# Performance work log

Measured on AMD Instinct MI355X. Metric: run time of the kernel, lower is better.

The kernel has to match this reference:

```python
import math
import jax, jax.numpy as jnp
from jax import lax
import numpy as np

D_MODEL = 2048
BATCH = 4
SEQ = 2048
DEPTH = 1
DEC_BATCH = 128
DEC_SEQ = 8

N_META = 16
SSD_HEADS = 32
SSD_HEAD_DIM = 64
SSD_D_INNER = SSD_HEADS * SSD_HEAD_DIM
SSD_GROUPS = 2
SSD_STATE = 128
SSD_CONV = 4
SSD_CONV_DIM = SSD_D_INNER + 2 * SSD_GROUPS * SSD_STATE
ML_HEADS = 8
ML_QK_DIM = 128
ML_V_DIM = 256
ML_D_INNER = ML_HEADS * ML_V_DIM
MIX_WIDTH = SSD_D_INNER + ML_D_INNER
D_FF = 5632
FFN_CONV = 3
CHUNK = 128
EPS = 1e-6

IN_SIZES = [SSD_D_INNER,
            SSD_CONV_DIM,
            SSD_HEADS,
            ML_HEADS * ML_QK_DIM,
            ML_HEADS * ML_QK_DIM,
            ML_D_INNER,
            ML_HEADS,
            ML_HEADS,
            ML_D_INNER]
IN_COLS = int(sum(IN_SIZES))
IN_SPLITS = [int(s) for s in np.cumsum(IN_SIZES)[:-1]]


def rmsnorm(x, w):
    xf = x.astype(jnp.float32)
    r = lax.rsqrt(jnp.mean(xf * xf, axis=-1, keepdims=True) + EPS)
    return (xf * r).astype(x.dtype) * w


def causal_dwconv(x, buf, w, b):
    K = w.shape[0]
    T = x.shape[1]
    xp = jnp.concatenate([buf.astype(x.dtype), x], axis=1)
    y = b
    for j in range(K):
        y = y + xp[:, j:j + T] * w[j]
    return y, xp[:, xp.shape[1] - (K - 1):]


def to_chunks(a, L):
    Bsz, T = a.shape[0], a.shape[1]
    return jnp.moveaxis(a.reshape(Bsz, T // L, L, *a.shape[2:]), 1, 0)


def from_chunks(a):
    a = jnp.moveaxis(a, 0, 1)
    return a.reshape(a.shape[0], a.shape[1] * a.shape[2], *a.shape[3:])


def ssd_scan(x, dt, A, Bm, Cm, S0, L):
    Bsz, T, H, P = x.shape
    G, N = Bm.shape[2], Bm.shape[3]
    E = H // G
    f32 = jnp.float32
    xs = to_chunks(x.astype(f32).reshape(Bsz, T, G, E, P), L)
    dts = to_chunks(dt.astype(f32).reshape(Bsz, T, G, E), L)
    Bs = to_chunks(Bm.astype(f32), L)
    Cs = to_chunks(Cm.astype(f32), L)
    Ag = A.astype(f32).reshape(G, E)
    causal = jnp.tril(jnp.ones((L, L), dtype=bool))

    def step(S, inp):
        xc, dtc, Bc, Cc = inp
        cum = jnp.cumsum(dtc * Ag, axis=1)
        seg = cum[:, :, None] - cum[:, None, :]
        decay = jnp.exp(jnp.where(causal[None, :, :, None, None], seg, -jnp.inf))
        CB = jnp.einsum('btgn,bsgn->btsg', Cc, Bc)
        y = jnp.einsum('btsg,btsge,bsge,bsgep->btgep', CB, decay, dtc, xc)
        y = y + jnp.einsum('btgn,bgepn,btge->btgep', Cc, S, jnp.exp(cum))
        tail = jnp.exp(cum[:, -1:] - cum) * dtc
        S = S * jnp.exp(cum[:, -1])[..., None, None] + jnp.einsum('bsgn,bsge,bsgep->bgepn', Bc, tail, xc)
        return S, y

    S, ys = lax.scan(step, S0.astype(f32).reshape(Bsz, G, E, P, N), (xs, dts, Bs, Cs))
    return from_chunks(ys).reshape(Bsz, T, H, P), S.reshape(Bsz, H, P, N)


def mlstm_scan(q, k, v, ig, lf, C0, n0, m0, L):
    f32 = jnp.float32
    qs, ks, vs = (to_chunks(a.astype(f32), L) for a in (q, k, v))
    is_, fs = to_chunks(ig, L), to_chunks(lf, L)
    causal = jnp.tril(jnp.ones((L, L), dtype=bool))

    def step(carry, inp):
        Cp, npv, mp = carry
        qc, kc, vc, ic, fc = inp
        F = jnp.cumsum(fc, axis=1)
        Dm = F[:, :, None] - F[:, None, :] + ic[:, None, :]
        Dm = jnp.where(causal[None, :, :, None], Dm, -jnp.inf)
        inter = F + mp[:, None]
        m_t = jnp.maximum(jnp.max(Dm, axis=2), inter)
        W = jnp.exp(Dm - m_t[:, :, None]) * jnp.einsum('bthd,bshd->btsh', qc, kc)
        wi = jnp.exp(inter - m_t)
        num = jnp.einsum('btsh,bshv->bthv', W, vc) + wi[..., None] * jnp.einsum('bthd,bhdv->bthv', qc, Cp)
        den = jnp.sum(W, axis=2) + wi * jnp.einsum('bthd,bhd->bth', qc, npv)
        h = num / jnp.maximum(jnp.abs(den), jnp.exp(-m_t))[..., None]
        FL = F[:, -1]
        lw = FL[:, None] - F + ic
        m_new = jnp.maximum(FL + mp, jnp.max(lw, axis=1))
        sc = jnp.exp(lw - m_new[:, None])
        dec = jnp.exp(FL + mp - m_new)
        C_new = dec[..., None, None] * Cp + jnp.einsum('bsh,bshd,bshv->bhdv', sc, kc, vc)
        n_new = dec[..., None] * npv + jnp.einsum('bsh,bshd->bhd', sc, kc)
        return (C_new, n_new, m_new), h

    (C, n, m), hs = lax.scan(step, (C0.astype(f32), n0.astype(f32), m0.astype(f32)), (qs, ks, vs, is_, fs))
    return from_chunks(hs), C, n, m


def hybrid_layer(h, seg_lens, states, params):
    conv_buf, S, Cst, nst, mst, ffn_buf = states
    (norm1_w, w_in, ssd_conv_w, ssd_conv_b, ssd_dt_bias, ssd_A_log, ssd_D, ssd_norm_w,
     ml_i_bias, ml_f_bias, ml_norm_w, w_out, norm2_w, w_up, ffn_conv_w, ffn_conv_b, w_down) = params
    Bsz, T, _ = h.shape
    f32 = jnp.float32
    u = rmsnorm(h, norm1_w) @ w_in
    z, xBC, dt_raw, q, k, v, i_raw, f_raw, o_raw = jnp.split(u, IN_SPLITS, axis=-1)
    xBC, conv_new = causal_dwconv(xBC, conv_buf, ssd_conv_w, ssd_conv_b)
    xBC = jax.nn.silu(xBC)
    xs, Bm, Cm = jnp.split(xBC, [SSD_D_INNER, SSD_D_INNER + SSD_GROUPS * SSD_STATE], axis=-1)
    xs = xs.reshape(Bsz, T, SSD_HEADS, SSD_HEAD_DIM)
    Bm = Bm.reshape(Bsz, T, SSD_GROUPS, SSD_STATE)
    Cm = Cm.reshape(Bsz, T, SSD_GROUPS, SSD_STATE)
    dt = jax.nn.softplus(dt_raw.astype(f32) + ssd_dt_bias.astype(f32))
    A = -jnp.exp(ssd_A_log.astype(f32))
    q = q.reshape(Bsz, T, ML_HEADS, ML_QK_DIM)
    k = k.reshape(Bsz, T, ML_HEADS, ML_QK_DIM) * (ML_QK_DIM ** -0.5)
    v = v.reshape(Bsz, T, ML_HEADS, ML_V_DIM)
    ig = i_raw.astype(f32) + ml_i_bias.astype(f32)
    lf = jax.nn.log_sigmoid(f_raw.astype(f32) + ml_f_bias.astype(f32))
    y_ssd_parts, h_ml_parts = [], []
    start = 0
    for Lseg in seg_lens:
        sl = slice(start, start + Lseg)
        L = math.gcd(Lseg, CHUNK)
        y_seg, S = ssd_scan(xs[:, sl], dt[:, sl], A, Bm[:, sl], Cm[:, sl], S, L)
        h_seg, Cst, nst, mst = mlstm_scan(q[:, sl], k[:, sl], v[:, sl], ig[:, sl], lf[:, sl], Cst, nst, mst, L)
        y_ssd_parts.append(y_seg)
        h_ml_parts.append(h_seg)
        start += Lseg
    y_ssd = jnp.concatenate(y_ssd_parts, axis=1)
    y_ssd = (y_ssd + ssd_D.astype(f32)[:, None] * xs.astype(f32)).astype(h.dtype)
    y_ssd = rmsnorm(y_ssd.reshape(Bsz, T, SSD_D_INNER) * jax.nn.silu(z), ssd_norm_w)
    h_ml = jnp.concatenate(h_ml_parts, axis=1).astype(h.dtype)
    h_ml = rmsnorm(h_ml, ml_norm_w.reshape(ML_HEADS, ML_V_DIM)).reshape(Bsz, T, ML_D_INNER)
    y_ml = jax.nn.sigmoid(o_raw) * h_ml
    h = h + jnp.concatenate([y_ssd, y_ml], axis=-1) @ w_out
    up = rmsnorm(h, norm2_w) @ w_up
    up, ffn_new = causal_dwconv(up, ffn_buf, ffn_conv_w, ffn_conv_b)
    gate, val = jnp.split(up, 2, axis=-1)
    h = h + (jax.nn.silu(gate) * val) @ w_down
    new_states = (conv_new, S.astype(conv_new.dtype), Cst, nst, mst, ffn_new)
    return h, new_states


def setup_inputs(seed: int = 0) -> dict:
    key = jax.random.key(seed)
    ks = jax.random.split(key, 32)
    f32 = jnp.float32
    nrm = lambda kk, shape, s: jax.random.normal(kk, shape, f32) * s
    dt0 = jnp.exp(jax.random.uniform(ks[16], (DEPTH, SSD_HEADS), f32, math.log(1e-3), math.log(1e-1)))
    return {
        "x_prompt": nrm(ks[0], (BATCH, SEQ, D_MODEL), 1.0),
        "x_sample": nrm(ks[1], (DEC_BATCH, DEC_SEQ, D_MODEL), 1.0),
        "state_ssd_conv": nrm(ks[2], (DEPTH, DEC_BATCH, SSD_CONV - 1, SSD_CONV_DIM), 1.0),
        "state_ssd": nrm(ks[3], (DEPTH, DEC_BATCH, SSD_HEADS, SSD_HEAD_DIM, SSD_STATE), 0.1),
        "state_mlstm_C": nrm(ks[4], (DEPTH, DEC_BATCH, ML_HEADS, ML_QK_DIM, ML_V_DIM), 0.1),
        "state_mlstm_n": jnp.abs(nrm(ks[5], (DEPTH, DEC_BATCH, ML_HEADS, ML_QK_DIM), 0.5)),
        "state_mlstm_m": nrm(ks[6], (DEPTH, DEC_BATCH, ML_HEADS), 0.5),
        "state_ffn_conv": nrm(ks[7], (DEPTH, DEC_BATCH, FFN_CONV - 1, 2 * D_FF), 1.0),
        "meta_tokens": nrm(ks[8], (N_META, D_MODEL), 1.0),
        "norm1_w": 1.0 + nrm(ks[9], (DEPTH, D_MODEL), 0.02),
        "w_in": nrm(ks[10], (DEPTH, D_MODEL, IN_COLS), D_MODEL ** -0.5),
        "ssd_conv_w": nrm(ks[11], (DEPTH, SSD_CONV, SSD_CONV_DIM), SSD_CONV ** -0.5),
        "ssd_conv_b": nrm(ks[12], (DEPTH, SSD_CONV_DIM), 0.02),
        "ssd_dt_bias": dt0 + jnp.log(-jnp.expm1(-dt0)),
        "ssd_A_log": jnp.log(jax.random.uniform(ks[13], (DEPTH, SSD_HEADS), f32, 1.0, 16.0)),
        "ssd_D": 1.0 + nrm(ks[14], (DEPTH, SSD_HEADS), 0.02),
        "ssd_norm_w": 1.0 + nrm(ks[15], (DEPTH, SSD_D_INNER), 0.02),
        "ml_i_bias": nrm(ks[17], (DEPTH, ML_HEADS), 0.1) - 1.0,
        "ml_f_bias": jax.random.uniform(ks[18], (DEPTH, ML_HEADS), f32, 3.0, 6.0),
        "ml_norm_w": 1.0 + nrm(ks[19], (DEPTH, ML_D_INNER), 0.02),
        "w_out": nrm(ks[20], (DEPTH, MIX_WIDTH, D_MODEL), MIX_WIDTH ** -0.5),
        "norm2_w": 1.0 + nrm(ks[21], (DEPTH, D_MODEL), 0.02),
        "w_up": nrm(ks[22], (DEPTH, D_MODEL, 2 * D_FF), D_MODEL ** -0.5),
        "ffn_conv_w": nrm(ks[23], (DEPTH, FFN_CONV, 2 * D_FF), FFN_CONV ** -0.5),
        "ffn_conv_b": nrm(ks[24], (DEPTH, 2 * D_FF), 0.02),
        "w_down": nrm(ks[25], (DEPTH, D_FF, D_MODEL), D_FF ** -0.5),
        "final_norm_w": 1.0 + nrm(ks[26], (D_MODEL,), 0.02),
# ... rest of the reference not shown
```

## Files before the change

### kernel.hip

```cpp
#include <hip/hip_runtime.h>
#include <hip/hip_cooperative_groups.h>
#include <cstdio>
namespace cg = cooperative_groups;

#define LAS __attribute__((address_space(3)))
typedef unsigned short bf16_t;
typedef short bf16x8 __attribute__((ext_vector_type(8)));
typedef float f32x4 __attribute__((ext_vector_type(4)));
typedef unsigned u32x4 __attribute__((ext_vector_type(4)));
typedef unsigned u32x2 __attribute__((ext_vector_type(2)));

constexpr int DM = 2048, MP = 9472, NVALID = 9280, NOUTROWS = 9216;
constexpr int N1P = 11008, N3 = 11264, DFF = 5632, MIXW = 4096;
constexpr int ROW_SAMPLE = 8192, ROW_META = 9216;
constexpr float EPS = 1e-6f;
constexpr int UC_Z = 0, UC_XBC = 2048, UC_Q = 4640, UC_K = 5664, UC_V = 6688, UC_O = 8752;
constexpr size_t WS_WIN = 0;
constexpr size_t WS_WOUT = WS_WIN + (size_t)N1P * 2048 * 2;
constexpr size_t WS_WUP = WS_WOUT + (size_t)2048 * 4096 * 2;
constexpr size_t WS_WDOWN = WS_WUP + (size_t)N3 * 2048 * 2;
constexpr size_t WS_XN = WS_WDOWN + (size_t)2048 * DFF * 2;
constexpr size_t WS_MIX = WS_XN + (size_t)MP * 2048 * 2;
constexpr size_t WS_ACT = WS_XN;
constexpr size_t WS_U = WS_MIX + (size_t)MP * MIXW * 2;
constexpr size_t WS_UP = WS_U;
constexpr size_t WS_H1 = WS_U + (size_t)MP * N3 * 2;
constexpr size_t WS_A2 = WS_H1 + (size_t)MP * 2048 * 4;
constexpr size_t WS_SF = WS_A2 + (size_t)MP * 2048 * 2;
constexpr size_t WS_SSQ = WS_SF + (size_t)MP * 64 * 4;
constexpr size_t WS_SSQM = WS_SSQ + (size_t)MP * 32 * 4;
constexpr size_t WS_SS2 = WS_SSQM + (size_t)MP * 32 * 4;
constexpr size_t WS_SS3 = WS_SS2 + (size_t)MP * 4;
constexpr size_t WS_END = WS_SS3 + (size_t)MP * 4;
constexpr size_t O_Y = 0;
constexpr size_t O_P_SSDCONV = 18874368, O_P_SSD = 18905088, O_P_MLC = 19953664, O_P_MLN = 21002240, O_P_MLM = 21006336, O_P_FFN = 21006368;
constexpr size_t O_S_SSDCONV = 21096480, O_S_SSD = 22079520, O_S_MLC = 55633952, O_S_MLN = 89188384, O_S_MLM = 89319456, O_S_FFN = 89320480;
constexpr size_t O_END = 92204064;
constexpr int LDS_BYTES = 147456;
constexpr int NPHASE = 9;
#ifndef CHL
#define CHL 64
#endif
constexpr int NCH = 1 + 2048 / CHL;
#ifndef PH_MASK
#define PH_MASK 0x1ff
#endif

struct Params {
    const float* in[27];
    float* out;
    unsigned char* ws;
    int ph_lo, ph_hi;
};

__device__ __forceinline__ unsigned pack2(float lo, float hi) { unsigned r; asm("v_cvt_pk_bf16_f32 %0, %1, %2" : "=v"(r) : "v"(lo), "v"(hi)); return r; }
__device__ __forceinline__ float bf_lo(unsigned u) { return __uint_as_float(u << 16); }
__device__ __forceinline__ float bf_hi(unsigned u) { return __uint_as_float(u & 0xffff0000u); }
__device__ __forceinline__ float bf2f(bf16_t h) { return __uint_as_float((unsigned)h << 16); }
__device__ __forceinline__ float silu_f(float x) { return x / (1.f + __expf(-x)); }
__device__ __forceinline__ float sigm_f(float x) { return 1.f / (1.f + __expf(-x)); }
__device__ __forceinline__ float softplus_f(float x) { return x > 20.f ? x : log1pf(__expf(x)); }
__device__ __forceinline__ float logsig_f(float x) { return fminf(x, 0.f) - log1pf(__expf(-fabsf(x))); }
__device__ __forceinline__ int opaque_tid() { int t = threadIdx.x; asm volatile("" : "+v"(t)); return t; }
__device__ __forceinline__ int opaque_bid() { int t = blockIdx.x; asm volatile("" : "+s"(t)); return t; }
__device__ __forceinline__ int row_of(int b, int pos) { return pos < 16 ? ROW_META + b * 16 + pos : b * 2048 + pos - 16; }
__device__ __forceinline__ float wave_sum(float v) {
    v += __shfl_xor(v, 32); v += __shfl_xor(v, 16); v += __shfl_xor(v, 8); v += __shfl_xor(v, 4); v += __shfl_xor(v, 2); v += __shfl_xor(v, 1); return v;
}
__device__ __forceinline__ const float* resid_row(const Params& p, int row) {
    if (row < ROW_SAMPLE) return p.in[0] + (size_t)row * DM;
    if (row < ROW_META) return p.in[1] + (size_t)(row - ROW_SAMPLE) * DM;
    if (row < NVALID) return p.in[8] + (size_t)((row - ROW_META) & 15) * DM;
    return nullptr;
}

namespace pg8 {
// ... 183 lines not shown
                    u32x4 o; o[0] = pack2(v0[0], v0[1]); o[1] = pack2(v0[2], v0[3]); o[2] = pack2(v1[0], v1[1]); o[3] = pack2(v1[2], v1[3]);
                    *(u32x4*)(rowp + bj * 128) = o;
                }
            }
    }
};
struct Epi4 {
    const float* H1; float* out; float* SS3;
    __device__ __forceinline__ void operator()(const AccT& acc, const pg8::Unit& u, int wr, int wc, int fr, int fq) const {
        const int row0 = u.pm * 256 + wr * 64 + fr, col0 = u.pn * 256 + wc * 32 + 8 * fq;
#pragma unroll
        for (int ai = 0; ai < 2; ++ai)
#pragma unroll
            for (int m = 0; m < 4; ++m) {
                const int row = row0 + ai * 128 + m * 16;
                if (row < NOUTROWS) {
                    float ss = 0.f;
#pragma unroll
                    for (int bj = 0; bj < 2; ++bj) {
                        const f32x4 v0 = acc[ai][bj][m][0] + *(const f32x4*)(H1 + (size_t)row * DM + col0 + bj * 128);
                        const f32x4 v1 = acc[ai][bj][m][1] + *(const f32x4*)(H1 + (size_t)row * DM + col0 + bj * 128 + 4);
                        *(f32x4*)(out + (size_t)row * DM + col0 + bj * 128) = v0; *(f32x4*)(out + (size_t)row * DM + col0 + bj * 128 + 4) = v1;
                        ss += v0[0] * v0[0] + v0[1] * v0[1] + v0[2] * v0[2] + v0[3] * v0[3] + v1[0] * v1[0] + v1[1] * v1[1] + v1[2] * v1[2] + v1[3] * v1[3];
                    }
                    ss += __shfl_xor(ss, 16); ss += __shfl_xor(ss, 32);
                    if (fq == 0) atomicAdd(SS3 + row, ss);
                }
            }
    }
};

__device__ __forceinline__ void transpose_tile(const float* W, bf16_t* WT, int K, int N, int kt, int nt_, unsigned char* smem) {
    float* tile = (float*)smem;
    const int tid = opaque_tid(), k0 = kt * 64, n0 = nt_ * 64;
#pragma unroll
    for (int i = 0; i < 2; ++i) {
        const int kr = (tid >> 4) + 32 * i, nc = (tid & 15) * 4, n = n0 + nc;
        f32x4 v = {0.f, 0.f, 0.f, 0.f};
        if (n < N) v = *(const f32x4*)(W + (size_t)(k0 + kr) * N + n);
        tile[kr * 65 + nc] = v[0]; tile[kr * 65 + nc + 1] = v[1]; tile[kr * 65 + nc + 2] = v[2]; tile[kr * 65 + nc + 3] = v[3];
    }
    __syncthreads();
    {
        const int nr = tid >> 3, kc = (tid & 7) * 8;
        u32x4 o;
        o[0] = pack2(tile[(kc + 0) * 65 + nr], tile[(kc + 1) * 65 + nr]); o[1] = pack2(tile[(kc + 2) * 65 + nr], tile[(kc + 3) * 65 + nr]);
        o[2] = pack2(tile[(kc + 4) * 65 + nr], tile[(kc + 5) * 65 + nr]); o[3] = pack2(tile[(kc + 6) * 65 + nr], tile[(kc + 7) * 65 + nr]);
        *(u32x4*)(WT + (size_t)(n0 + nr) * K + k0 + kc) = o;
    }
    __syncthreads();
}
__device__ __forceinline__ void phase_prep(const Params& p, unsigned char* smem) {
    const int tid = opaque_tid(), wid = tid >> 6, lane = tid & 63;
    { float* SS2 = (float*)(p.ws + WS_SS2); for (int i = opaque_bid() * 512 + tid; i < 2 * MP; i += gridDim.x * 512) SS2[i] = 0.f; }
    {
        bf16_t* XN = (bf16_t*)(p.ws + WS_XN); const float* nw = p.in[9];
        for (int row = opaque_bid() * 8 + wid; row < MP; row += gridDim.x * 8) {
            const float* src = resid_row(p, row);
            f32x4 v[8];
            float ss = 0.f;
#pragma unroll
            for (int it = 0; it < 4; ++it) {
                const int col = it * 512 + lane * 8;
                if (src) { v[2 * it] = *(const f32x4*)(src + col); v[2 * it + 1] = *(const f32x4*)(src + col + 4); }
                else { v[2 * it] = (f32x4){0.f, 0.f, 0.f, 0.f}; v[2 * it + 1] = (f32x4){0.f, 0.f, 0.f, 0.f}; }
#pragma unroll
                for (int j = 0; j < 4; ++j) ss += v[2 * it][j] * v[2 * it][j] + v[2 * it + 1][j] * v[2 * it + 1][j];
            }
            ss = wave_sum(ss);
            const float r = rsqrtf(ss * (1.f / 2048.f) + EPS);
#pragma unroll
            for (int it = 0; it < 4; ++it) {
                const int col = it * 512 + lane * 8;
                const f32x4 w0 = *(const f32x4*)(nw + col), w1 = *(const f32x4*)(nw + col + 4);
                const f32x4 a = v[2 * it] * r * w0, c = v[2 * it + 1] * r * w1;
                u32x4 o; o[0] = pack2(a[0], a[1]); o[1] = pack2(a[2], a[3]); o[2] = pack2(c[0], c[1]); o[3] = pack2(c[2], c[3]);
                *(u32x4*)(XN + (size_t)row * DM + col) = o;
            }
        }
    }
    constexpr int T_IN = 32 * 172, T_OUT = 64 * 32, T_UP = 32 * 176, T_DOWN = 88 * 32, T_ALL = T_IN + T_OUT + T_UP + T_DOWN;
    for (int t = opaque_bid(); t < T_ALL; t += gridDim.x) {
        if (t < T_IN) transpose_tile(p.in[10], (bf16_t*)(p.ws + WS_WIN), 2048, 10800, t % 32, t / 32, smem);
        else if (t < T_IN + T_OUT) { const int q = t - T_IN; transpose_tile(p.in[20], (bf16_t*)(p.ws + WS_WOUT), 4096, 2048, q % 64, q / 64, smem); }
        else if (t < T_IN + T_OUT + T_UP) { const int q = t - T_IN - T_OUT; transpose_tile(p.in[22], (bf16_t*)(p.ws + WS_WUP), 2048, N3, q % 32, q / 32, smem); }
        else { const int q = t - T_IN - T_OUT - T_UP; transpose_tile(p.in[25], (bf16_t*)(p.ws + WS_WDOWN), DFF, 2048, q % 88, q / 88, smem); }
    }
}

constexpr int RS = 272;
constexpr int L_QS = 0, L_KS = 34816, L_KT = 69632, L_VT = 104448, L_ST = 121856, L_SC = 139264;

template <bool ML>
__device__ __forceinline__ void load_block(const Params& p, float (&val)[8][4], int b, int p0, int Lv, int rb, int cg, int colbase, int chbase, float mlscale) {
    const bf16_t* U = (const bf16_t*)(p.ws + WS_U);
    const int t0 = rb * 8;
    if (t0 >= Lv) {
#pragma unroll
        for (int r = 0; r < 8; ++r)
#pragma unroll
            for (int i = 0; i < 4; ++i) val[r][i] = 0.f;
        return;
    }
    if (ML) {
#pragma unroll
        for (int r = 0; r < 8; ++r) {
            const int row = row_of(b, p0 + t0 + r);
            const u32x2 raw = *(const u32x2*)(U + (size_t)row * N1P + colbase + cg * 4);
            val[r][0] = bf_lo(raw[0]) * mlscale; val[r][1] = bf_hi(raw[0]) * mlscale; val[r][2] = bf_lo(raw[1]) * mlscale; val[r][3] = bf_hi(raw[1]) * mlscale;
        }
    } else {
        u32x2 raw[11];
#pragma unroll
        for (int rr = 0; rr < 11; ++rr) {
// ... 28 lines not shown
#pragma unroll
    for (int i = 0; i < 4; ++i) {
        const int row = cg * 4 + i;
        u32x4 o; o[0] = pack2(val[0][i] * s[0], val[1][i] * s[1]); o[1] = pack2(val[2][i] * s[2], val[3][i] * s[3]);
        o[2] = pack2(val[4][i] * s[4], val[5][i] * s[5]); o[3] = pack2(val[6][i] * s[6], val[7][i] * s[7]);
        *(u32x4*)(base + row * RS + ((rb ^ ((row >> 3) & 7)) << 4)) = o;
    }
}

template <bool ML>
__device__ __forceinline__ void prompt_scan(const Params& p, unsigned char* smem, int job) {
    const int tid = opaque_tid(), wid = __builtin_amdgcn_readfirstlane(tid >> 6), lane = tid & 63, fr = lane & 15, fq = lane >> 4;
    int b, h, vq = 0;
    if (ML) { b = job >> 5; h = (job >> 2) & 7; vq = job & 3; } else { b = job >> 5; h = job & 31; }
    const int g = h >> 4;
    const bf16_t* U = (const bf16_t*)(p.ws + WS_U);
    const float* SF = (const float*)(p.ws + WS_SF);
    bf16_t* MIX = (bf16_t*)(p.ws + WS_MIX);
    float* scb = (float*)(smem + L_SC);
    float *qn = scb + 1600, *nvec = scb + 1728, *mpp = scb + 1856;
    const int qcol = ML ? UC_Q + h * 128 : UC_XBC + 2304 + g * 128;
    const int kcol = ML ? UC_K + h * 128 : UC_XBC + 2048 + g * 128;
    const int vcol = ML ? UC_V + h * 256 + vq * 64 : UC_XBC + h * 64;
    const int gcol = ML ? UC_O + h * 256 + vq * 64 : UC_Z + h * 64;
    const int mixcol = ML ? 2048 + h * 256 + vq * 64 : h * 64;
    float A_h = 0.f, D_h = 0.f, dtb = 0.f, ib = 0.f, fb = 0.f;
    if (ML) { ib = p.in[17][h]; fb = p.in[18][h]; } else { A_h = -__expf(p.in[14][h]); D_h = p.in[15][h]; dtb = p.in[13][h]; }
    f32x4 st[4];
#pragma unroll
    for (int i = 0; i < 4; ++i) st[i] = (f32x4){0.f, 0.f, 0.f, 0.f};
    for (int i = tid; i < 64 * RS / 16; i += 512) *(u32x4*)(smem + L_ST + i * 16) = (u32x4){0u, 0u, 0u, 0u};
    if (tid < 128) nvec[tid] = 0.f;
    if (tid == 0) mpp[0] = 0.f;
    auto scalars = [&](int cc) {
        const int p0 = cc == 0 ? 0 : 16 + (cc - 1) * CHL, Lv = cc == 0 ? 16 : CHL;
        float* sc = scb + (cc & 1) * 800;
        float *rowv = sc, *colv = sc + 128, *colm = sc + 256, *ev = sc + 384, *scv = sc + 512, *dden = sc + 640, *misc = sc + 768;
        const int t0 = 2 * lane, t1 = t0 + 1;
        if (!ML) {
            float d0 = 0.f, d1 = 0.f;
            if (t0 < Lv) d0 = softplus_f(SF[(size_t)row_of(b, p0 + t0) * 64 + h] + dtb);
            if (t1 < Lv) d1 = softplus_f(SF[(size_t)row_of(b, p0 + t1) * 64 + h] + dtb);
            const float a0 = d0 * A_h, a1 = d1 * A_h;
            float inc = a0 + a1;
#pragma unroll
            for (int o = 1; o < 64; o <<= 1) { const float y = __shfl_up(inc, o); if (lane >= o) inc += y; }
            const float c1 = inc, c0 = inc - a1, cl = __shfl(inc, 63);
            rowv[t0] = c0; rowv[t1] = c1; colv[t0] = -c0; colv[t1] = -c1; colm[t0] = d0; colm[t1] = d1;
            ev[t0] = __expf(c0); ev[t1] = __expf(c1); scv[t0] = __expf(cl - c0) * d0; scv[t1] = __expf(cl - c1) * d1;
            if (lane == 0) misc[0] = __expf(cl);
        } else {
            float i0 = -INFINITY, i1 = -INFINITY, f0 = 0.f, f1 = 0.f;
            if (t0 < Lv) { const size_t r = (size_t)row_of(b, p0 + t0) * 64; i0 = SF[r + 32 + h] + ib; f0 = logsig_f(SF[r + 40 + h] + fb); }
            if (t1 < Lv) { const size_t r = (size_t)row_of(b, p0 + t1) * 64; i1 = SF[r + 32 + h] + ib; f1 = logsig_f(SF[r + 40 + h] + fb); }
            float inc = f0 + f1;
#pragma unroll
            for (int o = 1; o < 64; o <<= 1) { const float y = __shfl_up(inc, o); if (lane >= o) inc += y; }
            const float F1 = inc, F0 = inc - f1;
            const float g0 = i0 - F0, g1 = i1 - F1;
            float mx = fmaxf(g0, g1);
#pragma unroll
            for (int o = 1; o < 64; o <<= 1) { const float y = __shfl_up(mx, o); if (lane >= o) mx = fmaxf(mx, y); }
            float ex = __shfl_up(mx, 1); if (lane == 0) ex = -INFINITY;
            const float mp = mpp[0];
            const float M0 = fmaxf(fmaxf(ex, g0), mp), M1 = fmaxf(mx, mp);
            const float Ml = __shfl(M1, 63), Fl = __shfl(F1, 63);
            rowv[t0] = -M0; rowv[t1] = -M1; colv[t0] = g0; colv[t1] = g1; colm[t0] = 1.f; colm[t1] = 1.f;
            ev[t0] = __expf(mp - M0); ev[t1] = __expf(mp - M1); dden[t0] = __expf(-(F0 + M0)); dden[t1] = __expf(-(F1 + M1));
            scv[t0] = __expf(g0 - Ml); scv[t1] = __expf(g1 - Ml);
            if (lane == 0) { misc[0] = __expf(mp - Ml); mpp[0] = Fl + Ml; }
        }
    };
    __syncthreads();
    if (wid == 0) scalars(0);
    __syncthreads();
    const int tid_outer = tid;
    for (int c = 0; c < NCH; ++c) {
        int tid = tid_outer; asm volatile("" : "+v"(tid));
        const int lane = tid & 63, fr = lane & 15, fq = lane >> 4;
        const int p0 = c == 0 ? 0 : 16 + (c - 1) * CHL, Lv = c == 0 ? 16 : CHL;
        float* sc = scb + (c & 1) * 800;
        float *rowv = sc, *colv = sc + 128, *colm = sc + 256, *ev = sc + 384, *scv = sc + 512, *dden = sc + 640, *misc = sc + 768;
        if (wid == 0 && c + 1 < NCH) scalars(c + 1);
        {
            float val[8][4];
            load_block<ML>(p, val, b, p0, Lv, tid >> 5, tid & 31, qcol, 2304 + g * 128, 1.f);
            store_rows(smem + L_QS, val, tid >> 5, tid & 31);
            __builtin_amdgcn_sched_barrier(0);
            load_block<ML>(p, val, b, p0, Lv, tid >> 5, tid & 31, kcol, 2048 + g * 128, 0.08838834764831845f);
            store_rows(smem + L_KS, val, tid >> 5, tid & 31);
            store_cols(smem + L_KT, val, tid >> 5, tid & 31, scv);
            __builtin_amdgcn_sched_barrier(0);
            if (tid < 256) {
                load_block<ML>(p, val, b, p0, Lv, tid >> 4, tid & 15, vcol, h * 64, 1.f);
                store_cols(smem + L_VT, val, tid >> 4, tid & 15, nullptr);
            }
        }
        __syncthreads();
        const int t = 16 * wid + fr;
        const bool valid = t < Lv;
        const int row = row_of(b, p0 + (valid ? t : 0));
        u32x2 gate[4];
#pragma unroll
        for (int vb = 0; vb < 4; ++vb) gate[vb] = *(const u32x2*)(U + (size_t)row * N1P + gcol + 16 * vb + 4 * fq);
        if (ML) {
            const int tt = tid >> 2, part = tid & 3;
            float s = 0.f;
#pragma unroll
// ... 23 lines not shown
                    acc = __builtin_amdgcn_mfma_f32_16x16x32_bf16(kf, qf[kk], acc, 0, 0, 0);
                }
                const f32x4 cv = *(const f32x4*)(colv + 16 * sb + 4 * fq), cm = *(const f32x4*)(colm + 16 * sb + 4 * fq);
                float pv[4];
#pragma unroll
                for (int j = 0; j < 4; ++j) {
                    const int s = 16 * sb + 4 * fq + j;
                    const float w = (s <= t) ? __expf(rv + cv[j]) * cm[j] : 0.f;
                    pv[j] = acc[j] * w; rowsum += pv[j];
                }
                pk[sb] = (u32x2){pack2(pv[0], pv[1]), pack2(pv[2], pv[3])};
            }
        }
        __syncthreads();
#pragma unroll
        for (int sb = 0; sb < 8; ++sb) *(u32x2*)(smem + L_KS + t * RS + (16 * sb + 4 * fq) * 2) = pk[sb];
        rowsum += __shfl_xor(rowsum, 16); rowsum += __shfl_xor(rowsum, 32);
        if (ML) {
            const int d = tid >> 2, part = tid & 3;
            float s = 0.f;
#pragma unroll
            for (int cc = 0; cc < 4; ++cc) {
                const u32x4 raw = *(const u32x4*)(smem + L_KT + d * RS + (part * 4 + cc) * 16);
                s += bf_lo(raw[0]) + bf_hi(raw[0]) + bf_lo(raw[1]) + bf_hi(raw[1]) + bf_lo(raw[2]) + bf_hi(raw[2]) + bf_lo(raw[3]) + bf_hi(raw[3]);
            }
            s += __shfl_xor(s, 1); s += __shfl_xor(s, 2);
            if (part == 0) nvec[d] = misc[0] * nvec[d] + s;
        }
        __syncthreads();
        bf16x8 pf[4];
#pragma unroll
        for (int kk = 0; kk < 4; ++kk) pf[kk] = *(const bf16x8*)(smem + L_KS + t * RS + (kk * 32 + fq * 8) * 2);
        const float et = ev[t];
        float inv = 1.f;
        if (ML) inv = 1.f / fmaxf(fabsf(rowsum + et * qn[t]), dden[t]);
        float ss = 0.f;
#pragma unroll
        for (int vb = 0; vb < 4; ++vb) {
            f32x4 acc = {0.f, 0.f, 0.f, 0.f};
            const int vrow = 16 * vb + fr;
#pragma unroll
            for (int kk = 0; kk < 4; ++kk) {
                const bf16x8 sf = *(const bf16x8*)(smem + L_ST + vrow * RS + (kk * 32 + fq * 8) * 2);
                acc = __builtin_amdgcn_mfma_f32_16x16x32_bf16(sf, qf[kk], acc, 0, 0, 0);
            }
            acc *= et;
#pragma unroll
            for (int kk = 0; kk < 4; ++kk) {
                const bf16x8 vf = *(const bf16x8*)(smem + L_VT + vrow * RS + (((kk * 4 + fq) ^ ((vrow >> 3) & 7)) << 4));
                acc = __builtin_amdgcn_mfma_f32_16x16x32_bf16(vf, pf[kk], acc, 0, 0, 0);
            }
            const float gz[4] = {bf_lo(gate[vb][0]), bf_hi(gate[vb][0]), bf_lo(gate[vb][1]), bf_hi(gate[vb][1])};
            float o[4];
#pragma unroll
            for (int j = 0; j < 4; ++j) {
                if (ML) { const float hv = acc[j] * inv; ss += hv * hv; o[j] = hv * sigm_f(gz[j]); }
                else {
                    const int v = 16 * vb + 4 * fq + j;
                    const float xv = bf2f(*(const bf16_t*)(smem + L_VT + v * RS + (((t >> 3) ^ ((v >> 3) & 7)) << 4) + (t & 7) * 2));
                    const float y = (acc[j] + D_h * xv) * silu_f(gz[j]); ss += y * y; o[j] = y;
                }
            }
            if (valid) *(u32x2*)(MIX + (size_t)row * MIXW + mixcol + 16 * vb + 4 * fq) = (u32x2){pack2(o[0], o[1]), pack2(o[2], o[3])};
        }
        ss += __shfl_xor(ss, 16); ss += __shfl_xor(ss, 32);
        if (valid && fq == 0) {
            if (ML) ((float*)(p.ws + WS_SSQM))[(size_t)row * 32 + h * 4 + vq] = ss;
            else ((float*)(p.ws + WS_SSQ))[(size_t)row * 32 + h] = ss;
        }
        const float dec = misc[0];
#pragma unroll
        for (int vb = 0; vb < 4; ++vb) st[vb] *= dec;
#pragma unroll
        for (int kk = 0; kk < 4; ++kk) {
            const int drow = 16 * wid + fr;
            const bf16x8 kf = *(const bf16x8*)(smem + L_KT + drow * RS + (((kk * 4 + fq) ^ ((drow >> 3) & 7)) << 4));
#pragma unroll
            for (int vb = 0; vb < 4; ++vb) {
                const int vrow = 16 * vb + fr;
                const bf16x8 vf = *(const bf16x8*)(smem + L_VT + vrow * RS + (((kk * 4 + fq) ^ ((vrow >> 3) & 7)) << 4));
                st[vb] = __builtin_amdgcn_mfma_f32_16x16x32_bf16(kf, vf, st[vb], 0, 0, 0);
            }
        }
        __syncthreads();
#pragma unroll
        for (int vb = 0; vb < 4; ++vb)
            *(u32x2*)(smem + L_ST + (16 * vb + fr) * RS + (16 * wid + 4 * fq) * 2) = (u32x2){pack2(st[vb][0], st[vb][1]), pack2(st[vb][2], st[vb][3])};
    }
#pragma unroll
    for (int vb = 0; vb < 4; ++vb) {
        const int v = 16 * vb + fr, d0 = 16 * wid + 4 * fq;
        if (!ML) *(f32x4*)(p.out + O_P_SSD + ((size_t)(b * 32 + h) * 64 + v) * 128 + d0) = st[vb];
        else {
#pragma unroll
            for (int j = 0; j < 4; ++j) p.out[O_P_MLC + ((size_t)(b * 8 + h) * 128 + d0 + j) * 256 + vq * 64 + v] = st[vb][j];
        }
    }
    if (ML && vq == 0) {
        if (tid < 128) p.out[O_P_MLN + (size_t)(b * 8 + h) * 128 + tid] = nvec[tid];
        if (tid == 0) p.out[O_P_MLM + b * 8 + h] = mpp[0];
// ... 8 lines not shown
    const float* SF = (const float*)(p.ws + WS_SF);
    bf16_t* MIX = (bf16_t*)(p.ws + WS_MIX);
    float* Bc = (float*)smem; float* Cc = Bc + 1024; float* xall = Cc + 1024; float* G = xall + 8192; float* dts = G + 64; float* ssqp = dts + 128;
    const float* sconv = p.in[2]; const float* cw = p.in[11]; const float* cb = p.in[12];
#pragma unroll
    for (int q = 0; q < 3; ++q) {
        int ch; float* dst; int dstride = 0;
        if (q < 2) { ch = g * 1024 + tid + q * 512; dst = xall + tid + q * 512; dstride = 1024; }
        else { if (tid >= 256) break; const int which = tid >> 7, n = tid & 127; ch = 2048 + which * 256 + g * 128 + n; dst = (which ? Cc : Bc) + n; dstride = 128; }
        float xm3 = sconv[(size_t)(b * 3 + 0) * 2560 + ch], xm2 = sconv[(size_t)(b * 3 + 1) * 2560 + ch], xm1 = sconv[(size_t)(b * 3 + 2) * 2560 + ch];
        const float w0 = cw[ch], w1 = cw[2560 + ch], w2 = cw[5120 + ch], w3 = cw[7680 + ch], bb = cb[ch];
#pragma unroll
        for (int t = 0; t < 8; ++t) {
            const float x = bf2f(U[(size_t)(rowb + t) * N1P + UC_XBC + ch]);
            dst[t * dstride] = silu_f(bb + w0 * xm3 + w1 * xm2 + w2 * xm1 + w3 * x);
            xm3 = xm2; xm2 = xm1; xm1 = x;
        }
    }
    if (tid < 128) { const int hh = tid >> 3, t = tid & 7; dts[tid] = softplus_f(SF[(size_t)(rowb + t) * 64 + g * 16 + hh] + p.in[13][g * 16 + hh]); }
    __syncthreads();
    {
        const int pair = tid >> 3, part = tid & 7, t = pair >> 3, s = pair & 7;
        float sum = 0.f;
#pragma unroll
        for (int i = 0; i < 4; ++i) {
            const f32x4 c4 = *(const f32x4*)(Cc + t * 128 + part * 16 + i * 4), b4 = *(const f32x4*)(Bc + s * 128 + part * 16 + i * 4);
            sum += c4[0] * b4[0] + c4[1] * b4[1] + c4[2] * b4[2] + c4[3] * b4[3];
        }
        sum += __shfl_xor(sum, 1); sum += __shfl_xor(sum, 2); sum += __shfl_xor(sum, 4);
        if (part == 0) G[pair] = sum;
    }
    __syncthreads();
    const int pp = tid >> 3, nq = tid & 7;
    for (int hh = 0; hh < 16; ++hh) {
        const int h = g * 16 + hh;
        const float A_h = -__expf(p.in[14][h]), D_h = p.in[15][h];
        float dtv[8], cum[8];
        { float run = 0.f;
#pragma unroll
          for (int t = 0; t < 8; ++t) { dtv[t] = dts[hh * 8 + t]; run += dtv[t] * A_h; cum[t] = run; } }
        const size_t soff = ((size_t)(b * 32 + h) * 64 + pp) * 128 + nq * 4;
        f32x4 s0[4];
#pragma unroll
        for (int i = 0; i < 4; ++i) s0[i] = *(const f32x4*)(p.in[3] + soff + 32 * i);
        float cs[8];
#pragma unroll
        for (int t = 0; t < 8; ++t) {
            float sum = 0.f;
#pragma unroll
            for (int i = 0; i < 4; ++i) { const f32x4 c4 = *(const f32x4*)(Cc + t * 128 + nq * 4 + 32 * i); sum += c4[0] * s0[i][0] + c4[1] * s0[i][1] + c4[2] * s0[i][2] + c4[3] * s0[i][3]; }
            sum += __shfl_xor(sum, 1); sum += __shfl_xor(sum, 2); sum += __shfl_xor(sum, 4);
            cs[t] = sum;
        }
        float ycs = 0.f, ct = 0.f;
#pragma unroll
        for (int t = 0; t < 8; ++t) { ycs = (nq == t) ? cs[t] : ycs; ct = (nq == t) ? cum[t] : ct; }
        float y = __expf(ct) * ycs, xt = 0.f;
#pragma unroll
        for (int s = 0; s < 8; ++s) {
            const float xs = xall[s * 1024 + hh * 64 + pp];
            const float term = (s <= nq) ? G[nq * 8 + s] * __expf(ct - cum[s]) * dtv[s] * xs : 0.f;
            y += term; xt = (s == nq) ? xs : xt;
        }
        y += D_h * xt;
        const float z = bf2f(U[(size_t)(rowb + nq) * N1P + UC_Z + h * 64 + pp]);
        y *= silu_f(z);
        { const unsigned pk = pack2(y, 0.f); MIX[(size_t)(rowb + nq) * MIXW + h * 64 + pp] = (bf16_t)(pk & 0xffffu); }
        float sq = y * y; sq += __shfl_xor(sq, 8); sq += __shfl_xor(sq, 16); sq += __shfl_xor(sq, 32);
        if (lane < 8) ssqp[(hh * 8 + wid) * 8 + lane] = sq;
        const float cl = cum[7], dec = __expf(cl);
        float xw[8];
#pragma unroll
        for (int s = 0; s < 8; ++s) xw[s] = __expf(cl - cum[s]) * dtv[s] * xall[s * 1024 + hh * 64 + pp];
#pragma unroll
        for (int i = 0; i < 4; ++i) {
            f32x4 acc = s0[i] * dec;
#pragma unroll
// ... 79 lines not shown
        for (int s = 0; s < 8; ++s) cn += (scs[s] * ks[s * 128 + d]) * vv[s];
        *(f32x4*)(p.out + O_S_MLC + coff + (size_t)i * 256) = cn;
    }
    if (tid < 128) {
        float nn = dec * n0v[tid];
#pragma unroll
        for (int s = 0; s < 8; ++s) nn += scs[s] * ks[s * 128 + tid];
        p.out[O_S_MLN + (size_t)(b * 8 + h) * 128 + tid] = nn;
    }
    if (tid == 0) p.out[O_S_MLM + b * 8 + h] = m_new;
    {
        const int t = wid;
        float Mt = 0.f, Ft = 0.f;
#pragma unroll
        for (int q = 0; q < 8; ++q) { Mt = (t == q) ? M[q] : Mt; Ft = (t == q) ? F[q] : Ft; }
        f32x4 numc = {0.f, 0.f, 0.f, 0.f};
#pragma unroll
        for (int q = 0; q < 8; ++q) numc += *(const f32x4*)(red + (q * 8 + t) * 256 + lane * 4);
        const float et = __expf(mp - Mt);
        float den = et * qnv[t];
        f32x4 intra = {0.f, 0.f, 0.f, 0.f};
#pragma unroll
        for (int s = 0; s < 8; ++s) {
            if (s <= t) { const float w = __expf(gg[s] - Mt) * QK[t * 8 + s]; den += w; intra += w * vv[s]; }
        }
        const float dd = fmaxf(fabsf(den), __expf(-(Ft + Mt)));
        const f32x4 hv = (et * numc + intra) * (1.f / dd);
        float ss = hv[0] * hv[0] + hv[1] * hv[1] + hv[2] * hv[2] + hv[3] * hv[3];
        ss = wave_sum(ss);
        const u32x2 og = *(const u32x2*)(U + (size_t)(rowb + t) * N1P + UC_O + h * 256 + lane * 4);
        *(u32x2*)(MIX + (size_t)(rowb + t) * MIXW + 2048 + h * 256 + lane * 4) =
            (u32x2){pack2(hv[0] * sigm_f(bf_lo(og[0])), hv[1] * sigm_f(bf_hi(og[0]))), pack2(hv[2] * sigm_f(bf_lo(og[1])), hv[3] * sigm_f(bf_hi(og[1])))};
        if (lane < 4) ((float*)(p.ws + WS_SSQM))[(size_t)(rowb + t) * 32 + h * 4 + lane] = lane == 0 ? ss : 0.f;
    }
    __syncthreads();
}

__device__ __forceinline__ void phase_scan(const Params& p, unsigned char* smem) {
#ifndef SC_MASK
#define SC_MASK 15
#endif
    for (int j = opaque_bid(); j < 256; j += gridDim.x) { if (j < 128) { if (SC_MASK & 1) prompt_scan<false>(p, smem, j); } else { if (SC_MASK & 2) prompt_scan<true>(p, smem, j - 128); } }
    if (SC_MASK & 4) for (int j = opaque_bid(); j < 256; j += gridDim.x) sample_ssd(p, smem, j);
    if (SC_MASK & 8) for (int j = opaque_bid(); j < 1024; j += gridDim.x) sample_ml(p, smem, j);
}

__device__ __forceinline__ void phase_mixnorm(const Params& p) {
    const int tid = opaque_tid(), wid = tid >> 6, lane = tid & 63;
    bf16_t* MIX = (bf16_t*)(p.ws + WS_MIX);
    const float* SSQ = (const float*)(p.ws + WS_SSQ); const float* SSQM = (const float*)(p.ws + WS_SSQM);
    const float* w1 = p.in[16]; const float* w2 = p.in[19];
    for (int row = opaque_bid() * 8 + wid; row < NVALID; row += gridDim.x * 8) {
        float s = lane < 32 ? SSQ[(size_t)row * 32 + lane] : 0.f;
        s = wave_sum(s);
        const float r1 = rsqrtf(s * (1.f / 2048.f) + EPS);
        float m = lane < 32 ? SSQM[(size_t)row * 32 + lane] : 0.f;
        m += __shfl_xor(m, 1); m += __shfl_xor(m, 2);
        const float rh = rsqrtf(m * (1.f / 256.f) + EPS);
#pragma unroll
        for (int it = 0; it < 8; ++it) {
            const int col = it * 512 + lane * 8;
            const u32x4 raw = *(const u32x4*)(MIX + (size_t)row * MIXW + col);
            float scale; const float* wp;
            if (it < 4) { scale = r1; wp = w1 + col; }
            else { const int head = (it - 4) * 2 + (lane >> 5); scale = __shfl(rh, head * 4); wp = w2 + col - 2048; }
            const f32x4 wa = *(const f32x4*)wp, wb = *(const f32x4*)(wp + 4);
            u32x4 o;
            o[0] = pack2(bf_lo(raw[0]) * scale * wa[0], bf_hi(raw[0]) * scale * wa[1]); o[1] = pack2(bf_lo(raw[1]) * scale * wa[2], bf_hi(raw[1]) * scale * wa[3]);
            o[2] = pack2(bf_lo(raw[2]) * scale * wb[0], bf_hi(raw[2]) * scale * wb[1]); o[3] = pack2(bf_lo(raw[3]) * scale * wb[2], bf_hi(raw[3]) * scale * wb[3]);
            *(u32x4*)(MIX + (size_t)row * MIXW + col) = o;
        }
    }
    const bf16_t* U = (const bf16_t*)(p.ws + WS_U);
    for (int i = opaque_bid() * 512 + tid; i < 132 * 3 * 320; i += gridDim.x * 512) {
        const int cgp = i % 320, j = (i / 320) % 3, q = i / 960;
        int row; float* dst;
        if (q < 4) { row = q * 2048 + 2045 + j; dst = p.out + O_P_SSDCONV + (size_t)(q * 3 + j) * 2560 + cgp * 8; }
        else { row = ROW_SAMPLE + (q - 4) * 8 + 5 + j; dst = p.out + O_S_SSDCONV + (size_t)((q - 4) * 3 + j) * 2560 + cgp * 8; }
        const u32x4 raw = *(const u32x4*)(U + (size_t)row * N1P + UC_XBC + cgp * 8);
        *(f32x4*)dst = (f32x4){bf_lo(raw[0]), bf_hi(raw[0]), bf_lo(raw[1]), bf_hi(raw[1])};
        *(f32x4*)(dst + 4) = (f32x4){bf_lo(raw[2]), bf_hi(raw[2]), bf_lo(raw[3]), bf_hi(raw[3])};
    }
}

__device__ __forceinline__ void unpack8(const u32x4 raw, float (&x)[8]) {
#pragma unroll
    for (int i = 0; i < 4; ++i) { x[2 * i] = bf_lo(raw[i]); x[2 * i + 1] = bf_hi(raw[i]); }
}
__device__ __forceinline__ void phase_act(const Params& p) {
    const bf16_t* UP = (const bf16_t*)(p.ws + WS_UP); bf16_t* ACT = (bf16_t*)(p.ws + WS_ACT);
    const float* cw = p.in[23]; const float* cb = p.in[24]; const float* fst = p.in[7];
// ... 37 lines not shown
                g2[i] = g1[i]; g1[i] = gx[i]; v2[i] = v1[i]; v1[i] = vx[i];
            }
            u32x4 ov; ov[0] = pack2(o[0], o[1]); ov[1] = pack2(o[2], o[3]); ov[2] = pack2(o[4], o[5]); ov[3] = pack2(o[6], o[7]);
            *(u32x4*)(ACT + (size_t)(row0 + r) * DFF + c0) = ov;
        }
        if (from_state || pb >= 0) {
            float* dst = from_state ? p.out + O_S_FFN + (size_t)(sb * 2) * N3 : p.out + O_P_FFN + (size_t)(pb * 2) * N3;
            *(f32x4*)(dst + c0) = (f32x4){g2[0], g2[1], g2[2], g2[3]}; *(f32x4*)(dst + c0 + 4) = (f32x4){g2[4], g2[5], g2[6], g2[7]};
            *(f32x4*)(dst + N3 + c0) = (f32x4){g1[0], g1[1], g1[2], g1[3]}; *(f32x4*)(dst + N3 + c0 + 4) = (f32x4){g1[4], g1[5], g1[6], g1[7]};
            *(f32x4*)(dst + DFF + c0) = (f32x4){v2[0], v2[1], v2[2], v2[3]}; *(f32x4*)(dst + DFF + c0 + 4) = (f32x4){v2[4], v2[5], v2[6], v2[7]};
            *(f32x4*)(dst + N3 + DFF + c0) = (f32x4){v1[0], v1[1], v1[2], v1[3]}; *(f32x4*)(dst + N3 + DFF + c0 + 4) = (f32x4){v1[4], v1[5], v1[6], v1[7]};
        }
    }
}

__device__ __forceinline__ void phase_final(const Params& p) {
    const int tid = opaque_tid(), wid = tid >> 6, lane = tid & 63;
    const float* SS3 = (const float*)(p.ws + WS_SS3); const float* nw = p.in[26];
    for (int row = opaque_bid() * 8 + wid; row < NOUTROWS; row += gridDim.x * 8) {
        const float r = rsqrtf(SS3[row] * (1.f / 2048.f) + EPS);
        float* rp = p.out + (size_t)row * DM;
#pragma unroll
        for (int it = 0; it < 8; ++it) {
            const int col = it * 256 + lane * 4;
            const f32x4 v = *(const f32x4*)(rp + col), w = *(const f32x4*)(nw + col);
            *(f32x4*)(rp + col) = v * r * w;
        }
    }
}

__global__ void __launch_bounds__(512, 2) hymba_fwd(Params p0) {
    extern __shared__ __attribute__((aligned(16))) unsigned char smem[];
    cg::grid_group grid = cg::this_grid();
    for (int ph = p0.ph_lo; ph < p0.ph_hi; ++ph) {
        Params p = p0;
        asm volatile("" : "+s"(p.ws), "+s"(p.out));
        switch (ph) {
        case 0: if (PH_MASK & 1) phase_prep(p, smem); break;
        case 1: if (PH_MASK & 2) { pg8::Gemm g{(const bf16_t*)(p.ws + WS_XN), (const bf16_t*)(p.ws + WS_WIN), MP, N1P, 2048}; pg8::StaticOrder S; S.init(MP, N1P, gridDim.x, opaque_bid());
                  Epi1 E{(bf16_t*)(p.ws + WS_U), (float*)(p.ws + WS_SF)}; pg8::gemm_phase((LAS unsigned char*)smem, g, S, E); } break;
        case 2: if (PH_MASK & 4) phase_scan(p, smem); break;
        case 3: if (PH_MASK & 8) phase_mixnorm(p); break;
        case 4: if (PH_MASK & 16) { pg8::Gemm g{(const bf16_t*)(p.ws + WS_MIX), (const bf16_t*)(p.ws + WS_WOUT), MP, 2048, 4096}; pg8::StaticOrder S; S.init(MP, 2048, gridDim.x, opaque_bid());
                  Epi2 E{p}; pg8::gemm_phase((LAS unsigned char*)smem, g, S, E); } break;
        case 5: if (PH_MASK & 32) { pg8::Gemm g{(const bf16_t*)(p.ws + WS_A2), (const bf16_t*)(p.ws + WS_WUP), MP, N3, 2048}; pg8::StaticOrder S; S.init(MP, N3, gridDim.x, opaque_bid());
                  Epi3 E{(bf16_t*)(p.ws + WS_UP), (const float*)(p.ws + WS_SS2)}; pg8::gemm_phase((LAS unsigned char*)smem, g, S, E); } break;
        case 6: if (PH_MASK & 64) phase_act(p); break;
        case 7: if (PH_MASK & 128) { pg8::Gemm g{(const bf16_t*)(p.ws + WS_ACT), (const bf16_t*)(p.ws + WS_WDOWN), MP, 2048, DFF}; pg8::StaticOrder S; S.init(MP, 2048, gridDim.x, opaque_bid());
                  Epi4 E{(const float*)(p.ws + WS_H1), p.out, (float*)(p.ws + WS_SS3)}; pg8::gemm_phase((LAS unsigned char*)smem, g, S, E); } break;
        default: if (PH_MASK & 256) phase_final(p); break;
        }
        if (ph + 1 < p0.ph_hi) grid.sync();
    }
}

extern "C" void kernel_launch(void* const* d_in, const int* in_sizes, int n_in, void* d_out, int out_size, void* d_ws, size_t ws_size, hipStream_t stream) {
    static int grid_blocks = 0;
    if (grid_blocks == 0) {
        if (n_in != 27 || (size_t)out_size != O_END || ws_size < WS_END) {
            fprintf(stderr, "kernel_launch: unexpected shapes: n_in %d out %d ws %zu (need %zu)\n", n_in, out_size, ws_size, (size_t)WS_END); grid_blocks = -1; return; }
        int dev = 0, cus = 0, per_cu = 0;
        (void)hipGetDevice(&dev);
        (void)hipDeviceGetAttribute(&cus, hipDeviceAttributeMultiprocessorCount, dev);
        (void)hipFuncSetAttribute((const void*)hymba_fwd, hipFuncAttributeMaxDynamicSharedMemorySize, LDS_BYTES);
        (void)hipOccupancyMaxActiveBlocksPerMultiprocessor(&per_cu, (const void*)hymba_fwd, 512, LDS_BYTES);
        if (per_cu < 1) { fprintf(stderr, "kernel_launch: occupancy query says %d blocks per CU\n", per_cu); per_cu = 1; }
        grid_blocks = cus;
    }
    if (grid_blocks < 0) return;
    Params p{};
    for (int i = 0; i < 27; ++i) p.in[i] = (const float*)d_in[i];
    p.out = (float*)d_out; p.ws = (unsigned char*)d_ws; p.ph_lo = 0; p.ph_hi = NPHASE;
    void* args[] = {&p};
    hipError_t e = hipLaunchCooperativeKernel((const void*)hymba_fwd, dim3(grid_blocks), dim3(512), args, LDS_BYTES, stream);
    if (e != hipSuccess) fprintf(stderr, "cooperative launch failed: %s (grid %d)\n", hipGetErrorString(e), grid_blocks);
}
```

Measured before the change: 2.392 ms.

## Use larger scan chunks, wider weight-transpose tiles, deferred mLSTM normalisation, state prefetch

Raises the chunk length for the SSD and mLSTM chunked scans from 64 to 128, with separate macros for each. To allow this, the per-row mLSTM denominator is now stored to a new workspace array and applied in the mix-norm phase instead of inside the scan. The weight transpose now handles 64x256 tiles with all global loads issued before the LDS stores. The sample-path SSD state load is double-buffered across heads. A DUP_PHASE debug macro, off by default, is also added to re-run one phase.

New measurement: 2.183 ms. 1.1x faster.

```diff
diff --git a/kernel.hip b/kernel.hip
--- a/kernel.hip
+++ b/kernel.hip
@@ -31,17 +31,20 @@
 constexpr size_t WS_SSQM = WS_SSQ + (size_t)MP * 32 * 4;
 constexpr size_t WS_SS2 = WS_SSQM + (size_t)MP * 32 * 4;
 constexpr size_t WS_SS3 = WS_SS2 + (size_t)MP * 4;
-constexpr size_t WS_END = WS_SS3 + (size_t)MP * 4;
+constexpr size_t WS_DD = WS_SS3 + (size_t)MP * 4;
+constexpr size_t WS_END = WS_DD + (size_t)MP * 8 * 4;
 constexpr size_t O_Y = 0;
 constexpr size_t O_P_SSDCONV = 18874368, O_P_SSD = 18905088, O_P_MLC = 19953664, O_P_MLN = 21002240, O_P_MLM = 21006336, O_P_FFN = 21006368;
 constexpr size_t O_S_SSDCONV = 21096480, O_S_SSD = 22079520, O_S_MLC = 55633952, O_S_MLN = 89188384, O_S_MLM = 89319456, O_S_FFN = 89320480;
 constexpr size_t O_END = 92204064;
 constexpr int LDS_BYTES = 147456;
 constexpr int NPHASE = 9;
-#ifndef CHL
-#define CHL 64
+#ifndef CHL_SSD
+#define CHL_SSD 128
 #endif
-constexpr int NCH = 1 + 2048 / CHL;
+#ifndef CHL_ML
+#define CHL_ML 128
+#endif
 #ifndef PH_MASK
 #define PH_MASK 0x1ff
 #endif
@@ -291,20 +294,28 @@
 
 __device__ __forceinline__ void transpose_tile(const float* W, bf16_t* WT, int K, int N, int kt, int nt_, unsigned char* smem) {
     float* tile = (float*)smem;
-    const int tid = opaque_tid(), k0 = kt * 64, n0 = nt_ * 64;
-#pragma unroll
-    for (int i = 0; i < 2; ++i) {
-        const int kr = (tid >> 4) + 32 * i, nc = (tid & 15) * 4, n = n0 + nc;
-        f32x4 v = {0.f, 0.f, 0.f, 0.f};
-        if (n < N) v = *(const f32x4*)(W + (size_t)(k0 + kr) * N + n);
-        tile[kr * 65 + nc] = v[0]; tile[kr * 65 + nc + 1] = v[1]; tile[kr * 65 + nc + 2] = v[2]; tile[kr * 65 + nc + 3] = v[3];
-    }
-    __syncthreads();
-    {
-        const int nr = tid >> 3, kc = (tid & 7) * 8;
+    const int tid = opaque_tid(), k0 = kt * 64, n0 = nt_ * 256;
+    f32x4 v[8];
+    const int nc = (tid & 63) * 4, n = n0 + nc;
+#pragma unroll
+    for (int i = 0; i < 8; ++i) {
+        const int kr = (tid >> 6) + 8 * i;
+        v[i] = (f32x4){0.f, 0.f, 0.f, 0.f};
+        if (n < N) v[i] = *(const f32x4*)(W + (size_t)(k0 + kr) * N + n);
+    }
+#pragma unroll
+    for (int i = 0; i < 8; ++i) {
+        const int kr = (tid >> 6) + 8 * i;
+        tile[kr * 257 + nc] = v[i][0]; tile[kr * 257 + nc + 1] = v[i][1]; tile[kr * 257 + nc + 2] = v[i][2]; tile[kr * 257 + nc + 3] = v[i][3];
+    }
+    __syncthreads();
+    const int kc = (tid & 7) * 8;
+#pragma unroll
+    for (int q = 0; q < 4; ++q) {
+        const int nr = (tid >> 3) + 64 * q;
         u32x4 o;
-        o[0] = pack2(tile[(kc + 0) * 65 + nr], tile[(kc + 1) * 65 + nr]); o[1] = pack2(tile[(kc + 2) * 65 + nr], tile[(kc + 3) * 65 + nr]);
-        o[2] = pack2(tile[(kc + 4) * 65 + nr], tile[(kc + 5) * 65 + nr]); o[3] = pack2(tile[(kc + 6) * 65 + nr], tile[(kc + 7) * 65 + nr]);
+        o[0] = pack2(tile[(kc + 0) * 257 + nr], tile[(kc + 1) * 257 + nr]); o[1] = pack2(tile[(kc + 2) * 257 + nr], tile[(kc + 3) * 257 + nr]);
+        o[2] = pack2(tile[(kc + 4) * 257 + nr], tile[(kc + 5) * 257 + nr]); o[3] = pack2(tile[(kc + 6) * 257 + nr], tile[(kc + 7) * 257 + nr]);
         *(u32x4*)(WT + (size_t)(n0 + nr) * K + k0 + kc) = o;
     }
     __syncthreads();
@@ -338,7 +349,7 @@
             }
         }
     }
-    constexpr int T_IN = 32 * 172, T_OUT = 64 * 32, T_UP = 32 * 176, T_DOWN = 88 * 32, T_ALL = T_IN + T_OUT + T_UP + T_DOWN;
+    constexpr int T_IN = 32 * 43, T_OUT = 64 * 8, T_UP = 32 * 44, T_DOWN = 88 * 8, T_ALL = T_IN + T_OUT + T_UP + T_DOWN;
     for (int t = opaque_bid(); t < T_ALL; t += gridDim.x) {
         if (t < T_IN) transpose_tile(p.in[10], (bf16_t*)(p.ws + WS_WIN), 2048, 10800, t % 32, t / 32, smem);
         else if (t < T_IN + T_OUT) { const int q = t - T_IN; transpose_tile(p.in[20], (bf16_t*)(p.ws + WS_WOUT), 4096, 2048, q % 64, q / 64, smem); }
@@ -433,8 +444,9 @@
     for (int i = tid; i < 64 * RS / 16; i += 512) *(u32x4*)(smem + L_ST + i * 16) = (u32x4){0u, 0u, 0u, 0u};
     if (tid < 128) nvec[tid] = 0.f;
     if (tid == 0) mpp[0] = 0.f;
+    constexpr int CHLs = ML ? CHL_ML : CHL_SSD;
     auto scalars = [&](int cc) {
-        const int p0 = cc == 0 ? 0 : 16 + (cc - 1) * CHL, Lv = cc == 0 ? 16 : CHL;
+        const int p0 = cc == 0 ? 0 : 16 + (cc - 1) * CHLs, Lv = cc == 0 ? 16 : CHLs;
         float* sc = scb + (cc & 1) * 800;
         float *rowv = sc, *colv = sc + 128, *colm = sc + 256, *ev = sc + 384, *scv = sc + 512, *dden = sc + 640, *misc = sc + 768;
         const int t0 = 2 * lane, t1 = t0 + 1;
@@ -475,6 +487,7 @@
     __syncthreads();
     if (wid == 0) scalars(0);
     __syncthreads();
+    constexpr int CHL = ML ? CHL_ML : CHL_SSD, NCH = 1 + 2048 / CHL;
     const int tid_outer = tid;
     for (int c = 0; c < NCH; ++c) {
         int tid = tid_outer; asm volatile("" : "+v"(tid));
@@ -564,8 +577,8 @@
 #pragma unroll
         for (int kk = 0; kk < 4; ++kk) pf[kk] = *(const bf16x8*)(smem + L_KS + t * RS + (kk * 32 + fq * 8) * 2);
         const float et = ev[t];
-        float inv = 1.f;
-        if (ML) inv = 1.f / fmaxf(fabsf(rowsum + et * qn[t]), dden[t]);
+        float ddv = 1.f;
+        if (ML) ddv = fmaxf(fabsf(rowsum + et * qn[t]), dden[t]);
         float ss = 0.f;
 #pragma unroll
         for (int vb = 0; vb < 4; ++vb) {
@@ -586,7 +599,7 @@
             float o[4];
 #pragma unroll
             for (int j = 0; j < 4; ++j) {
-                if (ML) { const float hv = acc[j] * inv; ss += hv * hv; o[j] = hv * sigm_f(gz[j]); }
+                if (ML) { const float hv = acc[j]; ss += hv * hv; o[j] = hv * sigm_f(gz[j]); }
                 else {
                     const int v = 16 * vb + 4 * fq + j;
                     const float xv = bf2f(*(const bf16_t*)(smem + L_VT + v * RS + (((t >> 3) ^ ((v >> 3) & 7)) << 4) + (t & 7) * 2));
@@ -597,7 +610,7 @@
         }
         ss += __shfl_xor(ss, 16); ss += __shfl_xor(ss, 32);
         if (valid && fq == 0) {
-            if (ML) ((float*)(p.ws + WS_SSQM))[(size_t)row * 32 + h * 4 + vq] = ss;
+            if (ML) { ((float*)(p.ws + WS_SSQM))[(size_t)row * 32 + h * 4 + vq] = ss; if (vq == 0) ((float*)(p.ws + WS_DD))[(size_t)row * 8 + h] = ddv; }
             else ((float*)(p.ws + WS_SSQ))[(size_t)row * 32 + h] = ss;
         }
         const float dec = misc[0];
@@ -672,6 +685,9 @@
     }
     __syncthreads();
     const int pp = tid >> 3, nq = tid & 7;
+    f32x4 snext[4];
+#pragma unroll
+    for (int i = 0; i < 4; ++i) snext[i] = *(const f32x4*)(p.in[3] + ((size_t)(b * 32 + g * 16) * 64 + pp) * 128 + nq * 4 + 32 * i);
     for (int hh = 0; hh < 16; ++hh) {
         const int h = g * 16 + hh;
         const float A_h = -__expf(p.in[14][h]), D_h = p.in[15][h];
@@ -682,7 +698,11 @@
         const size_t soff = ((size_t)(b * 32 + h) * 64 + pp) * 128 + nq * 4;
         f32x4 s0[4];
 #pragma unroll
-        for (int i = 0; i < 4; ++i) s0[i] = *(const f32x4*)(p.in[3] + soff + 32 * i);
+        for (int i = 0; i < 4; ++i) s0[i] = snext[i];
+        if (hh + 1 < 16) {
+#pragma unroll
+            for (int i = 0; i < 4; ++i) snext[i] = *(const f32x4*)(p.in[3] + soff + 64 * 128 + 32 * i);
+        }
         float cs[8];
 #pragma unroll
         for (int t = 0; t < 8; ++t) {
@@ -828,6 +848,7 @@
         *(u32x2*)(MIX + (size_t)(rowb + t) * MIXW + 2048 + h * 256 + lane * 4) =
             (u32x2){pack2(hv[0] * sigm_f(bf_lo(og[0])), hv[1] * sigm_f(bf_hi(og[0]))), pack2(hv[2] * sigm_f(bf_lo(og[1])), hv[3] * sigm_f(bf_hi(og[1])))};
         if (lane < 4) ((float*)(p.ws + WS_SSQM))[(size_t)(rowb + t) * 32 + h * 4 + lane] = lane == 0 ? ss : 0.f;
+        if (lane == 0) ((float*)(p.ws + WS_DD))[(size_t)(rowb + t) * 8 + h] = 1.f;
     }
     __syncthreads();
 }
@@ -852,7 +873,9 @@
         const float r1 = rsqrtf(s * (1.f / 2048.f) + EPS);
         float m = lane < 32 ? SSQM[(size_t)row * 32 + lane] : 0.f;
         m += __shfl_xor(m, 1); m += __shfl_xor(m, 2);
-        const float rh = rsqrtf(m * (1.f / 256.f) + EPS);
+        const float ddh = lane < 32 ? ((const float*)(p.ws + WS_DD))[(size_t)row * 8 + (lane >> 2)] : 1.f;
+        const float idd = 1.f / ddh;
+        const float rh = rsqrtf(m * (1.f / 256.f) * idd * idd + EPS) * idd;
 #pragma unroll
         for (int it = 0; it < 8; ++it) {
             const int col = it * 512 + lane * 8;
@@ -956,7 +979,11 @@
 __global__ void __launch_bounds__(512, 2) hymba_fwd(Params p0) {
     extern __shared__ __attribute__((aligned(16))) unsigned char smem[];
     cg::grid_group grid = cg::this_grid();
-    for (int ph = p0.ph_lo; ph < p0.ph_hi; ++ph) {
+#ifndef DUP_PHASE
+#define DUP_PHASE -1
+#endif
+    for (int phx = p0.ph_lo; phx < p0.ph_hi + (DUP_PHASE >= 0 ? 1 : 0); ++phx) {
+        const int ph = (DUP_PHASE >= 0 && phx > DUP_PHASE) ? phx - 1 : phx;
         Params p = p0;
         asm volatile("" : "+s"(p.ws), "+s"(p.out));
         switch (ph) {
@@ -974,7 +1001,7 @@
                   Epi4 E{(const float*)(p.ws + WS_H1), p.out, (float*)(p.ws + WS_SS3)}; pg8::gemm_phase((LAS unsigned char*)smem, g, S, E); } break;
         default: if (PH_MASK & 256) phase_final(p); break;
         }
-        if (ph + 1 < p0.ph_hi) grid.sync();
+        if (phx + 1 < p0.ph_hi + (DUP_PHASE >= 0 ? 1 : 0)) grid.sync();
     }
 }
 
```
